# Kernel optimization log

Hardware: AMD Instinct MI355X
Metric: run time of the kernel (lower is better)

## Reference

```python
import jax
import jax.numpy as jnp
from jax import lax

D_MODEL = 1024
BATCH = 4
SEQ = 8192
DEPTH = 2

CTX_LEN = 256
GRID_W = 64
N_BRANCH = 3
BRANCH_W = 512
MLA_HEADS = 8
MLA_NOPE = 64
MLA_ROPE = 32
MLA_QK = MLA_NOPE + MLA_ROPE
MLA_V = BRANCH_W // MLA_HEADS
MLA_Q_LORA = 256
MLA_KV_LORA = 128
GLA_HEADS = 4
GLA_DK = (D_MODEL // 2) // GLA_HEADS
GLA_DV = BRANCH_W // GLA_HEADS
GLA_GATE_RANK = 16
GLA_GATE_NORMALIZER = 16.0
RET_HEADS = 4
RET_DK = BRANCH_W // RET_HEADS
RET_DV = BRANCH_W // RET_HEADS
D_FF = 2816
CONV_W = 3
CHUNK = 64
Q_BLOCK = 128
ROPE_THETA = 10000.0
RET_THETA = 10000.0
EPS = 1e-6
F32 = jnp.float32

IN_LAYOUT = (
    ('mla_q', MLA_Q_LORA),
    ('mla_kv', MLA_KV_LORA),
    ('mla_kr', MLA_ROPE),
    ('gla_q', GLA_HEADS * GLA_DK),
    ('gla_k', GLA_HEADS * GLA_DK),
    ('gla_v', GLA_HEADS * GLA_DV),
    ('gla_g', GLA_HEADS * GLA_DV),
    ('gla_rf', GLA_GATE_RANK),
    ('gla_rb', GLA_GATE_RANK),
    ('ret_q', RET_HEADS * RET_DK),
    ('ret_k', RET_HEADS * RET_DK),
    ('ret_v', RET_HEADS * RET_DV),
    ('ret_g', RET_HEADS * RET_DV),
    ('gate_mla', D_MODEL),
    ('gate_gla', D_MODEL),
    ('gate_ret', D_MODEL),
)
N_IN = sum(width for _, width in IN_LAYOUT)
CTX_SIDE = ('mla_kv', 'mla_kr', 'gla_k', 'gla_v', 'gla_rf', 'gla_rb', 'ret_k', 'ret_v')
QUERY_SIDE = ('mla_q', 'gla_q', 'gla_g', 'ret_q', 'ret_g', 'gate_mla', 'gate_gla', 'gate_ret')


def rms_norm(x, w=None):
    x32 = x.astype(F32)
    y = x32 * lax.rsqrt(jnp.mean(x32 * x32, axis=-1, keepdims=True) + EPS)
    if w is not None:
        y = y * w.astype(F32)
    return y.astype(x.dtype)


def modulate(x, shift, scale):
    return x * (1 + scale) + shift


def split_heads(t, n_heads):
    b, s, _ = t.shape
    return t.reshape(b, s, n_heads, -1).transpose(0, 2, 1, 3)


def merge_heads(t):
    b, h, s, d = t.shape
    return t.transpose(0, 2, 1, 3).reshape(b, s, h * d)


def in_proj(a, w, names):
    out, start = {}, 0
    for name, width in IN_LAYOUT:
        if name in names:
            out[name] = a @ w[:, start:start + width]
        start += width
    return out


def rope_tables(pos, dim, theta):
    inv = theta ** (-jnp.arange(dim // 2, dtype=F32) * 2.0 / dim)
    ang = pos.astype(F32)[:, None] * inv[None, :]
    return jnp.cos(ang), jnp.sin(ang)


def retention_tables(pos):
    inv = 1.0 / (RET_THETA ** jnp.linspace(0.0, 1.0, RET_DK // 2, dtype=F32))
    ang = pos.astype(F32)[:, None] * inv[None, :]
    return jnp.cos(ang), jnp.sin(ang)


def rotate_half(x, cos, sin):
    n = x.shape[-1] // 2
    x1, x2 = x[..., :n], x[..., n:]
    return jnp.concatenate([x1 * cos - x2 * sin, x1 * sin + x2 * cos], axis=-1).astype(x.dtype)


def axial_rope(x, tabs):
    cos_r, sin_r, cos_c, sin_c = tabs
    half = x.shape[-1] // 2
    return jnp.concatenate([rotate_half(x[..., :half], cos_r, sin_r),
                            rotate_half(x[..., half:], cos_c, sin_c)], axis=-1)


def mla_rope(t, tabs):
    if tabs is None:
        return t
    return jnp.concatenate([t[..., :MLA_NOPE], axial_rope(t[..., MLA_NOPE:], tabs)], axis=-1)


def mla_queries(cq, q_norm_a, w_qb, q_norm, tabs):
    q = split_heads(rms_norm(cq, q_norm_a) @ w_qb, MLA_HEADS)
    return mla_rope(rms_norm(q, q_norm), tabs)


def mla_keys_values(ckv, kr, kv_norm_a, w_kvb, k_norm, tabs):
    kv = split_heads(rms_norm(ckv, kv_norm_a) @ w_kvb, MLA_HEADS)
    b, h, t, _ = kv.shape
    k_rope = jnp.broadcast_to(kr[:, None], (b, h, t, MLA_ROPE))
    k = rms_norm(jnp.concatenate([kv[..., :MLA_NOPE], k_rope], axis=-1), k_norm)
    return mla_rope(k, tabs), kv[..., MLA_NOPE:]


def attend(q, k, v):
    s = jnp.einsum('bhqd,bhkd->bhqk', q, k, preferred_element_type=F32) * (MLA_QK ** -0.5)
    p = jax.nn.softmax(s, axis=-1).astype(v.dtype)
    return jnp.einsum('bhqk,bhkd->bhqd', p, v)


def blocked_attend(q, k, v):
    b, h, s, d = q.shape
    qb = jnp.moveaxis(q.reshape(b, h, s // Q_BLOCK, Q_BLOCK, d), 2, 0)
    ob = lax.map(lambda qi: attend(qi, k, v), qb)
    return jnp.moveaxis(ob, 0, 2).reshape(b, h, s, v.shape[-1])


def chunk_mask(inclusive):
    idx = jnp.arange(CHUNK)
    return idx[:, None] >= idx[None, :] if inclusive else idx[:, None] > idx[None, :]


def gla_chunk_scan(q, k, v, log_a, s0, inclusive):
    b_, h, t, dk = k.shape
    dv = v.shape[-1]
    n = t // CHUNK
    kc = k.reshape(b_, h, n, CHUNK, dk).astype(F32)
    vc = v.reshape(b_, h, n, CHUNK, dv).astype(F32)
    cum = jnp.cumsum(log_a.reshape(b_, h, n, CHUNK, dk).astype(F32), axis=3)
    cum_last = cum[:, :, :, -1]
    inc = jnp.einsum('bhnjd,bhnjv->bhndv', kc * jnp.exp(cum_last[:, :, :, None] - cum), vc)

    def step(s, xs):
        decay, u = xs
        return decay[..., None] * s + u, s

    s_final, s_start = lax.scan(step, s0, (jnp.moveaxis(jnp.exp(cum_last), 2, 0), jnp.moveaxis(inc, 2, 0)))
    if q is None:
        return None, s_final
    s_start = jnp.moveaxis(s_start, 0, 2)
    q_dec = q.reshape(b_, h, n, CHUNK, dk).astype(F32) * jnp.exp(cum)
    att = jnp.einsum('bhnid,bhnjd->bhnij', q_dec, kc * jnp.exp(-cum))
    att = jnp.where(chunk_mask(inclusive), att, 0.0)
    o = jnp.einsum('bhnij,bhnjv->bhniv', att, vc) + jnp.einsum('bhnid,bhndv->bhniv', q_dec, s_start)
    return o.reshape(b_, h, t, dv).astype(v.dtype), s_final


def ret_chunk_scan(q, k, v, log_g, s0, inclusive):
    b_, h, t, dk = k.shape
    dv = v.shape[-1]
    n = t // CHUNK
    idx = jnp.arange(CHUNK, dtype=F32)
    lg = log_g.astype(F32)
    kc = k.reshape(b_, h, n, CHUNK, dk).astype(F32)
    vc = v.reshape(b_, h, n, CHUNK, dv).astype(F32)
    zeta = jnp.exp((CHUNK - 1 - idx)[None, :] * lg[:, None])
    inc = jnp.einsum('bhnjd,bhnjv->bhndv', kc * zeta[None, :, None, :, None], vc)
    g_chunk = jnp.exp(CHUNK * lg)[None, :, None, None]

    def step(s, u):
        return g_chunk * s + u, s

    s_final, s_start = lax.scan(step, s0, jnp.moveaxis(inc, 2, 0))
    if q is None:
        return None, s_final
    s_start = jnp.moveaxis(s_start, 0, 2)
    mask = chunk_mask(inclusive)
    rel = jnp.where(mask, idx[:, None] - idx[None, :], 0.0)
    dmat = jnp.where(mask[None], jnp.exp(rel[None] * lg[:, None, None]), 0.0)
    xi = jnp.exp((idx + 1.0)[None, :] * lg[:, None])
    qc = q.reshape(b_, h, n, CHUNK, dk).astype(F32)
    att = jnp.einsum('bhnid,bhnjd->bhnij', qc, kc) * dmat[None, :, None]
    o = (jnp.einsum('bhnij,bhnjv->bhniv', att, vc)
         + jnp.einsum('bhnid,bhndv->bhniv', qc, s_start) * xi[None, :, None, :, None])
    return o.reshape(b_, h, t, dv).astype(v.dtype), s_final


def scan_both_directions(chunk_fn, q, k, v, dec_f, dec_b, s_f, s_b, per_token_decay):
    rev = lambda t: None if t is None else jnp.flip(t, axis=2)
    o_f, s_f = chunk_fn(q, k, v, dec_f, s_f, True)
    o_b, s_b = chunk_fn(rev(q), rev(k), rev(v), rev(dec_b) if per_token_decay else dec_b, s_b, False)
    o = None if q is None else o_f + rev(o_b)
    return o, s_f, s_b


def gla_log_decay(r, w2, b):
    return jax.nn.log_sigmoid((r @ w2 + b).astype(F32)) / GLA_GATE_NORMALIZER


def gated_head_norm(o, g, w):
    return merge_heads(rms_norm(o, w)).astype(g.dtype) * jax.nn.silu(g)


def gated_merge(ys, gs, b_gate, w_branch, w_out):
    out = None
    for n in range(N_BRANCH):
        term = jax.nn.sigmoid(gs[n] + b_gate[n]) * (ys[n] @ w_branch[n])
        out = term if out is None else out + term
    return out @ w_out


def token_mixers(a, ac, need_ctx, lat_tabs, ret_lat_tabs, ret_ctx_tabs, w_in, b_gate,
                 mla_q_norm_a, mla_w_qb, mla_kv_norm_a, mla_w_kvb, mla_q_norm, mla_k_norm,
                 gla_w_gk2, gla_b_gk, gla_o_norm, ret_decay, w_branch, w_out):
    bsz = a.shape[0]
    p = in_proj(a, w_in, CTX_SIDE + QUERY_SIDE)
    pc = in_proj(ac, w_in, CTX_SIDE + QUERY_SIDE if need_ctx else CTX_SIDE)

    k_c, v_c = mla_keys_values(pc['mla_kv'], pc['mla_kr'], mla_kv_norm_a, mla_w_kvb, mla_k_norm, None)
    k_l, v_l = mla_keys_values(p['mla_kv'], p['mla_kr'], mla_kv_norm_a, mla_w_kvb, mla_k_norm, lat_tabs)
    q_l = mla_queries(p['mla_q'], mla_q_norm_a, mla_w_qb, mla_q_norm, lat_tabs)
    y_mla = merge_heads(blocked_attend(q_l, jnp.concatenate([k_c, k_l], axis=2),
                                       jnp.concatenate([v_c, v_l], axis=2)))

    def gla_inputs(z, with_q):
        q = split_heads(z['gla_q'], GLA_HEADS) * (GLA_DK ** -0.5) if with_q else None
        k = split_heads(z['gla_k'], GLA_HEADS)
        v = split_heads(z['gla_v'], GLA_HEADS)
        la_f = split_heads(gla_log_decay(z['gla_rf'], gla_w_gk2[0], gla_b_gk[0]), GLA_HEADS)
        la_b = split_heads(gla_log_decay(z['gla_rb'], gla_w_gk2[1], gla_b_gk[1]), GLA_HEADS)
        return q, k, v, la_f, la_b

    zg = jnp.zeros((bsz, GLA_HEADS, GLA_DK, GLA_DV), F32)
    o_gc, sg_f, sg_b = scan_both_directions(gla_chunk_scan, *gla_inputs(pc, need_ctx), zg, zg, True)
    o_gl, _, _ = scan_both_directions(gla_chunk_scan, *gla_inputs(p, True), sg_f, sg_b, True)
    y_gla = gated_head_norm(o_gl, p['gla_g'], gla_o_norm)

    log_g = -jnp.exp(ret_decay.astype(F32))

    def ret_inputs(z, tabs, with_q):
        q = rotate_half(split_heads(z['ret_q'], RET_HEADS), *tabs) if with_q else None
        k = rotate_half(split_heads(z['ret_k'], RET_HEADS), *tabs) * (RET_DK ** -0.5)
        v = split_heads(z['ret_v'], RET_HEADS)
        return q, k, v

    zr = jnp.zeros((bsz, RET_HEADS, RET_DK, RET_DV), F32)
    o_rc, sr_f, sr_b = scan_both_directions(ret_chunk_scan, *ret_inputs(pc, ret_ctx_tabs, need_ctx),
                                            log_g[0], log_g[1], zr, zr, False)
    o_rl, _, _ = scan_both_directions(ret_chunk_scan, *ret_inputs(p, ret_lat_tabs, True),
                                      log_g[0], log_g[1], sr_f, sr_b, False)
    y_ret = gated_head_norm(o_rl, p['ret_g'], None)

    y = gated_merge((y_mla, y_gla, y_ret), (p['gate_mla'], p['gate_gla'], p['gate_ret']),
                    b_gate, w_branch, w_out)
    if not need_ctx:
        return y, None
    q_c = mla_queries(pc['mla_q'], mla_q_norm_a, mla_w_qb, mla_q_norm, None)
    y_c = gated_merge((merge_heads(attend(q_c, k_c, v_c)),
                       gated_head_norm(o_gc, pc['gla_g'], gla_o_norm),
                       gated_head_norm(o_rc, pc['ret_g'], None)),
                      (pc['gate_mla'], pc['gate_gla'], pc['gate_ret']), b_gate, w_branch, w_out)
    return y, y_c

# ... rest of the reference not shown
```

## Files before the change

kernel.hip:

```cpp
#include <hip/hip_runtime.h>
#include <hip/hip_bf16.h>
#include <hip/hip_cooperative_groups.h>
#include <cstdio>
#include <cstdint>
namespace cg = cooperative_groups;
#define DI __device__ __forceinline__
#define LAS __attribute__((address_space(3)))
namespace pg8 {
#define PG8_LAS __attribute__((address_space(3)))
typedef unsigned short bf16_t;
typedef short bf16x8 __attribute__((ext_vector_type(8)));
typedef float f32x4 __attribute__((ext_vector_type(4)));
typedef unsigned u32x4 __attribute__((ext_vector_type(4)));
constexpr int BM = 256, BK = 64, HALF = 128, HTB = HALF * BK * 2  , STAGE_BYTES = 8 * HTB, NXCD = 8, WGM = 8;

__host__ __device__ __forceinline__ int lds_byte(int r, int c) { const int st = (r >> 4) * 2 + (c >> 5), rr = r & 15, cc = c & 31, ob = rr * 64 + cc * 2; return st * 1024 + (ob ^ (((ob >> 9) & 1) << 5)); }
__host__ __device__ __forceinline__ void stage_rc(int b, int& R, int& C) { const int st = b / 1024, sb = b % 1024, swz = sb ^ (((sb >> 9) & 1) << 5); R = (st >> 1) * 16 + swz / 64; C = (st & 1) * 32 + (swz % 64) / 2; }
__host__ __device__ __forceinline__ int perm32(int rho) { const int n = rho >> 4, i = rho & 15; return 8 * (i >> 2) + 4 * n + (i & 3); }

struct Unit { int pm, pn; };
struct Gemm { const bf16_t* A; const bf16_t* Bt; int M, N, K, lda; };

struct StaticOrder {
    int nM, nN, nwg, G, c;
// ... 531 lines not shown
    if (pm >= TL / 256) return;
    bf16_t* ACT = (bf16_t*)(P.ws + WS_G); const float* HALO = (const float*)(P.ws + WS_U);
    const float* wdw = P.in[I_WDW] + (size_t)l * 3 * DFF;
    for (int c = threadIdx.x; c < 2 * DFF; c += NTHREADS) {
        const int which = c >= DFF, ch = which ? c - DFF : c;
        if (which == 0) {
            if ((pm & 31) == 0) continue;
            const float* hf = HALO + ((size_t)pm * 6 + 0) * DFF + ch; const float g_prev = HALO[((size_t)(pm - 1) * 6 + 3) * DFF + ch];
            ACT[(size_t)(pm * 256) * DFF + ch] = f2bf(gelu_gate(hf[DFF] + wdw[ch] * g_prev, hf[2 * DFF]));
        } else {
            if ((pm & 31) == 31) continue;
            const float* hl = HALO + ((size_t)pm * 6 + 3) * DFF + ch; const float g_next = HALO[((size_t)(pm + 1) * 6 + 0) * DFF + ch];
            ACT[(size_t)(pm * 256 + 255) * DFF + ch] = f2bf(gelu_gate(hl[DFF] + wdw[2 * DFF + ch] * g_next, hl[2 * DFF]));
        }
    }
}
DI void phase_convfix_mine(const Params& P, int l, int M) {
    pg8::StaticOrder S; S.init(M, 1024, (int)gridDim.x, (int)blockIdx.x);
    pg8::Unit u; int prev = -1;
    for (int i = 0; S.next(i, u); ++i) { if (u.pm != prev) convfix_tile(P, l, u.pm); prev = u.pm; }
    asm volatile("s_waitcnt vmcnt(0)" ::: "memory");
    __syncthreads();
}
template <int MODE>
DI void run_gemm(LAS unsigned char* lds, const bf16_t* A, int lda, const bf16_t* Bt, int M, int N, int K, const Epi<MODE>& E) {
    int Kop = K; if (K < 512) asm volatile("" : "+s"(Kop));
    pg8::Gemm g{A, Bt, M, N, Kop, lda}; pg8::StaticOrder S; S.init(M, N, (int)gridDim.x, (int)blockIdx.x);
    pg8::gemm_phase<Epi<MODE>, pg8::StaticOrder, true, true>((PG8_LAS unsigned char*)lds, g, S, E);
}
DI void run_gemm_ffnconv(LAS unsigned char* lds, const bf16_t* A, const bf16_t* Bt, int M, const EpiFfnConv& E) {
    pg8::Gemm g{A, Bt, M, 5632, 1024, 1024}; pg8::StaticOrder S; S.init(M, 5632, (int)gridDim.x, (int)blockIdx.x);
    pg8::gemm_phase<EpiFfnConv, pg8::StaticOrder, true, true>((PG8_LAS unsigned char*)lds, g, S, E);
}

DI void phase_qkpost(const Params& P, int l, LAS unsigned* lmax, const bool probe = false) {
    const int tid = threadIdx.x, wave = tid >> 6, lane = tid & 63, gw = blockIdx.x * NWAVES + wave, ngw = gridDim.x * NWAVES;
    const bf16_t* __restrict__ SM = (const bf16_t*)(P.ws + WS_SM); bf16_t* __restrict__ Q = (bf16_t*)(P.ws + WS_Q); bf16_t* __restrict__ K = (bf16_t*)(P.ws + WS_K); bf16_t* __restrict__ V = (bf16_t*)(P.ws + WS_V);
    const f32x2* __restrict__ ROPE = (const f32x2*)(P.ws + WS_ROPE);
    const float* qn = P.in[I_QN] + l * 96; const float* kn = P.in[I_KN] + l * 96;
    const int s = lane & 7, h = lane >> 3;
    float qnw[12], knw[12];
#pragma unroll
    for (int i = 0; i < 8; ++i) { qnw[i] = qn[8 * s + i]; knw[i] = kn[8 * s + i]; }
#pragma unroll
    for (int i = 0; i < 4; ++i) { qnw[8 + i] = qn[64 + 4 * s + i]; knw[8 + i] = kn[64 + 4 * s + i]; }
    const bool second = (s & 2) != 0;
// ... 123 lines not shown
#pragma unroll
        for (int r = 0; r < 4; ++r) {
            float a0[8], a1[8], a2[8], uu[8], o[8];
            unpack8(g[r], a0); unpack8(g[r + 1], a1); unpack8(g[r + 2], a2); unpack8(u[r], uu);
#pragma unroll
            for (int k = 0; k < 8; ++k) {
                const float x = w0[k] * a0[k] + w1[k] * a1[k] + w2[k] * a2[k] + bb[k];
                const float t2 = 1.5957691216057308f * (x + 0.044715f * x * x * x);
                o[k] = x / (1.f + __expf(-t2)) * uu[k];
            }
            *(u32x4*)(U + (size_t)(m0 + r) * DFF + c) = pack8(o);
        }
    }
}

namespace att {
constexpr int NW = 8, QBLK = 32, KVBLK = 64;
constexpr float SCALE = 0.10206207261596575f;
constexpr float THR = 8.f;
constexpr int SHM_V = 64 * 128 * 2, SHM_K = 64 * 256, SHM_ATTN = 2 * SHM_V + 2 * SHM_K + NW * 64 * 4;
#define KSWZ(row, colB) ((row) * 256 + ((colB) ^ (((row) & 7) << 4)))
#define SBAR() __builtin_amdgcn_sched_barrier(0)
DI int crow(int r, int hi) { return (r & 3) + 8 * (r >> 2) + 4 * hi; }
DI unsigned cvtpk(float lo, float hi) { unsigned r; asm volatile("v_cvt_pk_bf16_f32 %0, %1, %2" : "=v"(r) : "v"(lo), "v"(hi)); return r; }
DI bf16x8 ld8(const bf16_t* p) { return *reinterpret_cast<const bf16x8*>(p); }

constexpr float THR2 = 11.5f;
DI void partialSM(f32x16& p0, f32x16& p1, float& m_reg, float& mn, float& alpha) {
  float pmax = p0[0]; for (int r = 1; r < 16; ++r) pmax = fmaxf(pmax, p0[r]); for (int r = 0; r < 16; ++r) pmax = fmaxf(pmax, p1[r]);
  { auto rr = __builtin_amdgcn_permlane32_swap(__float_as_uint(pmax), __float_as_uint(pmax), false, false);
    pmax = fmaxf(__uint_as_float(rr[0]), __uint_as_float(rr[1])); }
  if (__builtin_expect(__all(pmax - m_reg <= THR2), 1)) { mn = m_reg; alpha = 1.f; }
  else { mn = fmaxf(m_reg, pmax); alpha = __builtin_amdgcn_exp2f(m_reg - mn); m_reg = mn; }
  for (int r = 0; r < 16; ++r) p0[r] -= mn; for (int r = 0; r < 16; ++r) p1[r] -= mn;
  for (int r = 0; r < 16; ++r) p0[r] = __builtin_amdgcn_exp2f(p0[r]);
}
DI void partialSM_fix(f32x16& p0) { for (int r = 0; r < 16; ++r) p0[r] = __builtin_amdgcn_exp2f(p0[r]); }
DI void finishSM(f32x16& p0, f32x16& p1, float alpha, float& l_reg, bf16x8& pa0, bf16x8& pa1, bf16x8& pa2, bf16x8& pa3) {
  for (int r = 0; r < 16; ++r) p1[r] = __builtin_amdgcn_exp2f(p1[r]);
  float ps = 0; for (int r = 0; r < 16; ++r) ps += p0[r]; for (int r = 0; r < 16; ++r) ps += p1[r];
  { auto rr = __builtin_amdgcn_permlane32_swap(__float_as_uint(ps), __float_as_uint(ps), false, false);
    ps = __uint_as_float(rr[0]) + __uint_as_float(rr[1]); }
  l_reg = l_reg * alpha + ps;
#define PK4(P, BASE, OUT) do { unsigned a0 = cvtpk(P[BASE + 0], P[BASE + 1]), a1 = cvtpk(P[BASE + 2], P[BASE + 3]);   \
    unsigned b0 = cvtpk(P[BASE + 4], P[BASE + 5]), b1 = cvtpk(P[BASE + 6], P[BASE + 7]);                              \
    auto r0 = __builtin_amdgcn_permlane32_swap(a0, b0, false, false); auto r1 = __builtin_amdgcn_permlane32_swap(a1, b1, false, false); \
    u32x4 w = {r0[0], r1[0], r0[1], r1[1]}; OUT = *reinterpret_cast<bf16x8*>(&w); } while (0)
// ... 27 lines not shown
  od = __builtin_amdgcn_mfma_f32_32x32x16_bf16(pa3, PK(l3, h3), od, 0, 0, 0);
#undef PK
}
DI void pv_d0(f32x16* o, int vb, bf16x8 pa0, bf16x8 pa1, bf16x8 pa2, bf16x8 pa3) {
  pv_one<0>(o[0], vb, pa0, pa1, pa2, pa3); pv_one<1>(o[1], vb, pa0, pa1, pa2, pa3);
}

template <bool FIX>
DI void attn_unit(const bf16_t* Qg, bf16_t* Og, int ldo, const bf16_t* Kg, const bf16_t* Vg, int qrow0, int h, int ctxrow0, int latrow0, int NT, char* lds, float bound) {
  const int tid = threadIdx.x, wid = tid >> 6, lane = tid & 63, r32 = lane & 31, hi = lane >> 5;
  char* V_lds = lds; char* K_lds = lds + 2 * SHM_V;
  float* ws = (float*)(lds + 2 * SHM_V + 2 * SHM_K) + wid * 64; float* li_l = ws; float* al_l = ws + 32;
  float m_reg = -1e30f, l_reg = 0; f32x16 o[2] = {}; bf16x8 qr[6];
  const f32x16 init = {}; (void)bound;
  const bf16_t* Qw = Qg + (size_t)(qrow0 + wid * QBLK + r32) * 768;
#pragma unroll
  for (int d0 = 0; d0 < 6; ++d0) qr[d0] = ld8(Qw + (d0 < 4 ? 64 * h + 16 * d0 + 8 * hi : 512 + 32 * h + 16 * (d0 - 4) + 8 * hi));
  const int vr = tid >> 3, vc = tid & 7, vst = v_st(vr, 8 * vc), vcol = 64 * h + 8 * vc;
  const int c0 = tid, c1 = 512 + (tid & 255);
  const int kr0 = c0 / 12, kc0 = c0 % 12, kr1 = c1 / 12, kc1 = c1 % 12;
  const int kcol0 = kc0 < 8 ? 64 * h + 8 * kc0 : 512 + 32 * h + 8 * (kc0 - 8), kcol1 = kc1 < 8 ? 64 * h + 8 * kc1 : 512 + 32 * h + 8 * (kc1 - 8);
  const int kst0 = KSWZ(kr0, kc0 * 16), kst1 = KSWZ(kr1, kc1 * 16);
  const int vb0 = (int)(uintptr_t)V_lds + v_rd_base(lane);
  struct { bf16x8 vs0, ks0, ks1; } sr_[2];
#define TROW(j) ((j) < 4 ? ctxrow0 + 64 * (j) : latrow0 + 64 * ((j) - 4))
#define SLOAD(i, j) do { const int rb_ = TROW(j); sr_[i].vs0 = ld8(Vg + (size_t)(rb_ + vr) * 512 + vcol); \
    sr_[i].ks0 = ld8(Kg + (size_t)(rb_ + kr0) * 768 + kcol0); sr_[i].ks1 = ld8(Kg + (size_t)(rb_ + kr1) * 768 + kcol1); } while (0)
#define SWRITE(b, i) do { *(bf16x8*)(V_lds + (b) * SHM_V + vst) = sr_[i].vs0; \
    *(bf16x8*)(K_lds + (b) * SHM_K + kst0) = sr_[i].ks0; *(bf16x8*)(K_lds + (b) * SHM_K + kst1) = sr_[i].ks1; } while (0)
#define SWAIT() asm volatile("s_waitcnt vmcnt(3)" ::: "memory")
#define PSM(p0_, p1_, mn_, al_) do { if (FIX) { partialSM_fix(p0_); al_ = 1.f; } else partialSM(p0_, p1_, m_reg, mn_, al_); } while (0)
#define RESC(a) do { if (!FIX) if (__any((a) < 1.f)) { if (hi == 0) al_l[r32] = (a); asm volatile("s_waitcnt lgkmcnt(0)" ::: "memory"); \
    for (int d = 0; d < 2; ++d) for (int r = 0; r < 16; ++r) o[d][r] *= al_l[crow(r, hi)]; } } while (0)
  f32x16 pA0, pA1, pB0, pB1; float mnA, mnB, alA, alB; bf16x8 pa0, pa1, pa2, pa3;
  constexpr int SE = 0, SO = 1;
  SLOAD(SE, 0); asm volatile("s_waitcnt vmcnt(0)" ::: "memory"); SWRITE(0, SE); __syncthreads();
  qkt<FIX>(pA0, pA1, K_lds, qr, r32, hi, init); PSM(pA0, pA1, mnA, alA);
  SLOAD(SO, 1); if (2 < NT) SLOAD(SE, 2);
  SWAIT(); SWRITE(1, SO); __syncthreads();
  for (int j = 1; j + 1 < NT; j += 2) {
    SBAR(); qkt<FIX>(pB0, pB1, K_lds + SHM_K, qr, r32, hi, init);
    finishSM(pA0, pA1, alA, l_reg, pa0, pa1, pa2, pa3); SBAR();
    SLOAD(SO, j + 2); SBAR();
    pv_d0(o, vb0, pa0, pa1, pa2, pa3); PSM(pB0, pB1, mnB, alB);
    __syncthreads(); SWAIT(); SWRITE(0, SE);
    RESC(alB); __syncthreads();
    SBAR(); qkt<FIX>(pA0, pA1, K_lds, qr, r32, hi, init);
    finishSM(pB0, pB1, alB, l_reg, pa0, pa1, pa2, pa3); SBAR();
    if (j + 3 < NT) SLOAD(SE, j + 3); SBAR();
    pv_d0(o, vb0 + SHM_V, pa0, pa1, pa2, pa3); PSM(pA0, pA1, mnA, alA);
    __syncthreads(); SWAIT(); SWRITE(1, SO);
    RESC(alA); __syncthreads();
// ... 58 lines not shown
DI void phase_scan(const Params& P, int l, char* lds, const int pass) {
    using namespace scn;
    const int tid = threadIdx.x, wid = tid >> 6, lane = tid & 63, r32 = lane & 31, hi = lane >> 5;
    const bf16_t* R4 = (const bf16_t*)(P.ws + WS_R4); const bf16_t* SM = (const bf16_t*)(P.ws + WS_SM);
    bf16_t* UST = (bf16_t*)(P.ws + WS_WT + US_OFF); float* DLG = (float*)(P.ws + WS_WT + DL_OFF);
    const int nitems = pass == 1 ? 192 : 256;
    for (int item = blockIdx.x; item < nitems; item += gridDim.x) {
        bool gla; int seg, g;
        if (pass == 1) { gla = item < 128; if (gla) { seg = item & 3; g = item >> 2; } else { seg = (item - 128) & 1; g = (item - 128) >> 1; } }
        else { gla = item < 160; if (gla) { seg = item % 5; g = item / 5; } else { seg = (item - 160) % 3; g = (item - 160) / 3; } }
        const int dir = g & 1, hh = (g >> 1) & 3, b = g >> 3, hd = hh + (gla ? 0 : 4);
        const int uidx0 = gla ? g * 4 : 128 + g * 2;
        const int n0 = gla ? seg * 26 + (seg < 2 ? seg : 2) : 44 * seg, nlen = gla ? (seg < 2 ? 27 : 26) : 44;
        const int qcol = gla ? hh * 128 : 1536 + hh * 128, kcol = gla ? 512 + hh * 128 : 2048 + hh * 128, vcol = (gla ? 1024 : 2560) + hh * 128;
        bf16_t* Od = (bf16_t*)(P.ws + (dir ? WS_OB : WS_OF)); const int ocol = hd * 128;
        const int pti = wid >> 2, pdj = wid & 3, pd = 32 * pdj + r32;
        const int vt = wid >> 1, dt0 = 2 * (wid & 1);
        bf16x8 w2h = {0, 0, 0, 0, 0, 0, 0, 0}, w2l = {0, 0, 0, 0, 0, 0, 0, 0}; float bias = 0.f, lg = 0.f;
        if (gla) { const float* W2 = P.in[I_GK2] + (size_t)(l * 2 + dir) * 16 * 512 + hh * 128 + pd;
#pragma unroll
            for (int j = 0; j < 8; ++j) { const float w = W2[(8 * hi + j) * 512]; const unsigned u = __float_as_uint(w) & 0xffff0000u; const float res = w - __uint_as_float(u);
                w2h[j] = (short)(u >> 16); w2l[j] = (short)(__float_as_uint(res) >> 16); }
            bias = P.in[I_BGK][(l * 2 + dir) * 512 + hh * 128 + pd]; }
        else lg = -expf(P.in[I_RDEC][(l * 2 + dir) * 4 + hh]);
        f32x16 S0 = {}, S1 = {}; float clsum = 0.f;
        __syncthreads();
        if (pass == 2) {
            for (int sp = 0; sp < seg; ++sp) {
                const bf16_t* U = UST + (size_t)(uidx0 + sp) * 16384; const float* DL = DLG + (size_t)(uidx0 + sp) * 128;
                const float e0 = __expf(DL[32 * dt0 + r32]), e1 = __expf(DL[32 * (dt0 + 1) + r32]);
#pragma unroll
                for (int r = 0; r < 16; ++r) { const int v = 32 * vt + crow(r, hi);
                    S0[r] = S0[r] * e0 + bf2f(U[v * 128 + 32 * dt0 + r32]); S1[r] = S1[r] * e1 + bf2f(U[v * 128 + 32 * (dt0 + 1) + r32]); }
            }
#pragma unroll
            for (int r = 0; r < 16; ++r) { const int v = 32 * vt + crow(r, hi);
                *(bf16_t*)(lds + ST + v * 272 + (32 * dt0 + r32) * 2) = f2bf(S0[r]); *(bf16_t*)(lds + ST + v * 272 + (32 * (dt0 + 1) + r32) * 2) = f2bf(S1[r]); }
            { const int i = tid >> 4, j = 32 + (tid & 15) * 2; *(unsigned*)(lds + PM + i * 144 + j * 2) = 0u; }
        }
        u32x4 pq0 = {0u, 0u, 0u, 0u}, pq1 = pq0, pk0, pk1, pr = pq0, pv0, pv1;
#define ROWBASE(n) (dir == 0 ? ((n) < 4 ? TL + b * CTX + 64 * (n) : b * SEQ + 64 * ((n) - 4)) : ((n) < 4 ? TL + b * CTX + 64 * (3 - (n)) : b * SEQ + 64 * (127 - ((n) - 4))))
#define SC_LOADQK(n) do { const int rb_ = ROWBASE(n); \
        if (pass == 2) { pq0 = *(const u32x4*)(R4 + (size_t)(rb_ + (tid >> 4)) * 3072 + qcol + 8 * (tid & 15)); pq1 = *(const u32x4*)(R4 + (size_t)(rb_ + 32 + (tid >> 4)) * 3072 + qcol + 8 * (tid & 15)); } \
        pk0 = *(const u32x4*)(R4 + (size_t)(rb_ + (tid >> 4)) * 3072 + kcol + 8 * (tid & 15)); pk1 = *(const u32x4*)(R4 + (size_t)(rb_ + 32 + (tid >> 4)) * 3072 + kcol + 8 * (tid & 15)); \
        if (tid < 128) pr = *(const u32x4*)(SM + (size_t)(rb_ + (tid >> 1)) * 512 + 416 + dir * 16 + 8 * (tid & 1)); } while (0)
#define SC_LOADV(n) do { const int rb_ = ROWBASE(n); \
        pv0 = *(const u32x4*)(R4 + (size_t)(rb_ + lane) * 3072 + vcol + 8 * wid); pv1 = *(const u32x4*)(R4 + (size_t)(rb_ + lane) * 3072 + vcol + 64 + 8 * wid); } while (0)
#define SC_STOREQK() do { if (pass == 2) { *(u32x4*)(lds + RQ + sr0 * 256 + (tid & 15) * 16) = pq0; *(u32x4*)(lds + RQ + sr1 * 256 + (tid & 15) * 16) = pq1; } \
        *(u32x4*)(lds + RK + sr0 * 256 + (tid & 15) * 16) = pk0; *(u32x4*)(lds + RK + sr1 * 256 + (tid & 15) * 16) = pk1; \
        if (tid < 128) *(u32x4*)(lds + RR + srr * 32 + (tid & 1) * 16) = pr; } while (0)
        const int sr0 = dir ? 63 - (tid >> 4) : (tid >> 4), sr1 = dir ? 31 - (tid >> 4) : 32 + (tid >> 4);
        const int srr = dir ? 63 - (tid >> 1) : (tid >> 1), svi = dir ? 63 - lane : lane;
        SC_LOADQK(n0); SC_STOREQK(); SC_LOADQK(n0 + 1); SC_LOADV(n0);
        for (int n = n0; n < n0 + nlen; ++n) {
            int r32v = r32, hiv = hi; asm volatile("" : "+v"(r32v), "+v"(hiv));
            SC_BAR();
            { char* vb = lds + VT + (8 * wid) * 144 + svi * 2;
              const unsigned w0[4] = {pv0.x, pv0.y, pv0.z, pv0.w}, w1[4] = {pv1.x, pv1.y, pv1.z, pv1.w};
#pragma unroll
              for (int e = 0; e < 4; ++e) { *(bf16_t*)(vb + (2 * e) * 144) = (bf16_t)(w0[e] & 0xffffu); *(bf16_t*)(vb + (2 * e + 1) * 144) = (bf16_t)(w0[e] >> 16);
                  *(bf16_t*)(vb + (64 + 2 * e) * 144) = (bf16_t)(w1[e] & 0xffffu); *(bf16_t*)(vb + (64 + 2 * e + 1) * 144) = (bf16_t)(w1[e] >> 16); }
              if (n + 1 < n0 + nlen) SC_LOADV(n + 1); }
            {
                f32x16 cum; float cl;
                if (gla) {
                    f32x16 la;
                    { const bf16x8 a0 = *(const bf16x8*)(lds + RR + (32 * pti + r32v) * 32 + hiv * 16);
                      la = SMFMA(a0, w2h, (f32x16{})); la = SMFMA(a0, w2l, la); }
                    float ssum = 0.f;
#pragma unroll
                    for (int r = 0; r < 16; ++r) { const float x0 = la[r] + bias;
                        la[r] = (fminf(x0, 0.f) - __logf(1.f + __expf(-fabsf(x0)))) * (1.f / 16.f);
                        ssum += la[r]; }
                    const float cs_own = ssum + __shfl_xor(ssum, 32);
                    if (hiv == 0) *(float*)(lds + CSUM + (pti * 128 + pd) * 4) = cs_own;
                    SC_BAR();
                    const float cs_other = *(const float*)(lds + CSUM + ((1 - pti) * 128 + pd) * 4);
                    cl = cs_own + cs_other;
                    bf16x8 tri0, tri1;
#pragma unroll
                    for (int j = 0; j < 8; ++j) { const int k0 = 8 * (j >> 2) + 4 * hiv + (j & 3);
                        tri0[j] = (short)(r32v >= k0 ? 0x3F80 : 0); tri1[j] = (short)(r32v >= k0 + 16 ? 0x3F80 : 0); }
                    cum = f32x16{};
#pragma unroll
                    for (int st = 0; st < 2; ++st) { bf16x8 h8, l8;
#pragma unroll
                        for (int j = 0; j < 8; ++j) { const float v = la[8 * st + j]; const unsigned u = __float_as_uint(v) & 0xffff0000u; const float res = v - __uint_as_float(u);
                            h8[j] = (short)(u >> 16); l8[j] = (short)(__float_as_uint(res) >> 16); }
                        const bf16x8 am = st ? tri1 : tri0; cum = SMFMA(am, h8, cum); cum = SMFMA(am, l8, cum); }
                    if (pti) {
#pragma unroll
                        for (int r = 0; r < 16; ++r) cum[r] += cs_other; }
                    __builtin_amdgcn_sched_barrier(0);
                } else {
#pragma unroll
                    for (int r = 0; r < 16; ++r) cum[r] = (float)(32 * pti + crow(r, hiv) + 1) * lg;
                    cl = 64.f * lg;
                }
                clsum += cl;
                {
                    const int ibase = 32 * pti + 4 * hiv; const float ecl = __expf(cl);
                    const char* rqb = lds + RQ + ibase * 256 + pd * 2; const char* rkb = lds + RK + ibase * 256 + pd * 2;
                    char* qdb = lds + QD + ibase * 272 + pd * 2; char* knb = lds + KN + ibase * 272 + pd * 2; char* keb = lds + KET + pd * 144 + ibase * 2;
                    if (pass == 2) {
#pragma unroll
                        for (int r = 0; r < 16; ++r) { const int cr = (r & 3) + 8 * (r >> 2);
                            const float c = cum[r]; const float e1 = __expf(c), e2 = __expf(-c);
                            const float q = bf2f(*(const bf16_t*)(rqb + cr * 256)), k = bf2f(*(const bf16_t*)(rkb + cr * 256));
                            const float kn = k * e2;
                            *(bf16_t*)(qdb + cr * 272) = f2bf(q * e1);
                            *(bf16_t*)(knb + cr * 272) = f2bf(kn);
                            *(bf16_t*)(keb + cr * 2) = f2bf(kn * ecl);
                            if ((r & 3) == 3) { asm volatile("" ::: "memory"); } }
                    } else {
#pragma unroll
                        for (int r = 0; r < 16; ++r) { const int cr = (r & 3) + 8 * (r >> 2);
                            const float k = bf2f(*(const bf16_t*)(rkb + cr * 256));
                            *(bf16_t*)(keb + cr * 2) = f2bf(k * __expf(cl - cum[r]));
                            if ((r & 3) == 3) { asm volatile("" ::: "memory"); } }
                    }
                    if (pti == 0 && hiv == 0) *(float*)(lds + DEC + pd * 4) = ecl;
                }
            }
            SC_BAR();
            if (n + 1 < n0 + nlen) { SC_STOREQK(); if (n + 2 < n0 + nlen) SC_LOADQK(n + 2); }
            f32x16 oacc = {};
            if (pass == 2) {
                if (wid < 3) {
                    const int ti = (wid + 1) >> 1, tj = wid >> 1; f32x16 T0 = {};
#pragma unroll
                    for (int kk = 0; kk < 8; ++kk) { const bf16x8 a = *(const bf16x8*)(lds + QD + (32 * ti + r32v) * 272 + (16 * kk + 8 * hiv) * 2), bb = *(const bf16x8*)(lds + KN + (32 * tj + r32v) * 272 + (16 * kk + 8 * hiv) * 2);
                        T0 = SMFMA(a, bb, T0); }
#pragma unroll
                    for (int r = 0; r < 16; ++r) { const int cr = (r & 3) + 8 * (r >> 2); const int ib = 32 * ti + 4 * hiv, j = 32 * tj + r32v; int jm = j - (dir ? 0 : 1) - ib; asm volatile("" : "+v"(jm));
                        *(bf16_t*)(lds + PM + ib * 144 + j * 2 + cr * 144) = f2bf(cr > jm ? T0[r] : 0.f); }
                }
                { const int ti = wid >> 2, vj = wid & 3;
#pragma unroll
                  for (int kk = 0; kk < 8; ++kk) { const bf16x8 a = *(const bf16x8*)(lds + QD + (32 * ti + r32v) * 272 + (16 * kk + 8 * hiv) * 2), bb = *(const bf16x8*)(lds + ST + (32 * vj + r32v) * 272 + (16 * kk + 8 * hiv) * 2);
                      oacc = SMFMA(a, bb, oacc); } }
            }
// ... 16 lines not shown
#pragma unroll
                  for (int r = 0; r < 16; ++r) { const int i = 32 * ti + crow(r, hiv), row = rb + (dir ? 63 - i : i);
                      Od[(size_t)row * 1024 + ocol + 32 * vj + r32v] = f2bf(oacc[r]); } }
#pragma unroll
                for (int r = 0; r < 16; ++r) { const int cr = (r & 3) + 8 * (r >> 2); char* stb = lds + ST + (32 * vt + 4 * hiv) * 272 + (32 * dt0 + r32v) * 2;
                    *(bf16_t*)(stb + cr * 272) = f2bf(S0[r]); *(bf16_t*)(stb + cr * 272 + 64) = f2bf(S1[r]); }
            }
        }
        if (pass == 1) {
            bf16_t* U = UST + (size_t)(uidx0 + seg) * 16384;
#pragma unroll
            for (int r = 0; r < 16; ++r) { const int v = 32 * vt + crow(r, hi);
                U[v * 128 + 32 * dt0 + r32] = f2bf(S0[r]); U[v * 128 + 32 * (dt0 + 1) + r32] = f2bf(S1[r]); }
            if (pti == 0 && hi == 0) DLG[(size_t)(uidx0 + seg) * 128 + pd] = clsum;
        }
#undef ROWBASE
#undef SC_LOADQK
#undef SC_LOADV
#undef SC_STOREQK
    }
    __syncthreads();
}

constexpr int PH_PER_LAYER = 14, N_PHASES = 1 + 2 * PH_PER_LAYER;
#ifndef PHEN
#define PHEN(q) 1
#endif
#ifdef PROBE_GEMM
#define REPG for (int rep_ = 0; rep_ < 2; ++rep_)
#else
#define REPG
#endif
#ifdef PROBE_EW
#define REPE for (int rep_ = 0; rep_ < 2; ++rep_)
#else
#define REPE
#endif
#define PH(k) if (lo <= (k) && (k) < hi && ((k) == lo || (xcd_barrier(xbar), true)))
template <int l>
DI void layer_program(const Params& P, int lo, int hi, LAS unsigned char* lds, unsigned char* lds_raw, const XcdBarrier& xbar) {
    constexpr int base = 1 + PH_PER_LAYER * l;
    constexpr int Mlat = (l == 0) ? TA : TL;
#define WSP(T, off) ((T*)(P.ws + (off)))
#define MODL (WSP(const float, WS_MOD) + (size_t)l * 5 * 6144)
#define HIN_L ((l == 0) ? P.in[I_X] : (const float*)P.out)
#define HIN_C ((l == 0) ? P.in[I_CTX] : WSP(const float, WS_HC))
    PH(base + 0) if (PHEN(0)) REPE { if (blockIdx.x == 0 && threadIdx.x < 64) WSP(unsigned, WS_QKM)[threadIdx.x] = 0u;
        phase_norm(HIN_L, HIN_C, P.in[I_N1W] + l * DM, MODL, 0, 1, WSP(bf16_t, WS_A), TA); if (l > 0) phase_wconv_mixer(P, l, lds); }
    PH(base + 1) if (PHEN(1)) { Epi<EM_INPROJ> E{}; E.O0 = WSP(bf16_t, WS_R4); E.O1 = WSP(bf16_t, WS_SM); E.fa = WSP(const float, WS_ROT); run_gemm<EM_INPROJ>(lds, WSP(bf16_t, WS_A), 1024, WSP(bf16_t, WS_WT) + WT_IN, TA, 3584, 1024, E); }
    PH(base + 2) if (PHEN(6)) phase_scan(P, l, (char*)lds_raw, 1);
    PH(base + 3) if (PHEN(6)) phase_scan(P, l, (char*)lds_raw, 2);
    PH(base + 4) if (PHEN(2)) REPG { { Epi<EM_PLAIN> E{}; E.O0 = WSP(bf16_t, WS_Q); E.ld0 = 768; run_gemm<EM_PLAIN>(lds, WSP(bf16_t, WS_SM), 512, WSP(bf16_t, WS_WT) + WT_QB, TA, 768, 256, E); }
                  { Epi<EM_KV> E2{}; E2.O0 = WSP(bf16_t, WS_K); E2.O1 = WSP(bf16_t, WS_V); run_gemm<EM_KV>(lds, WSP(bf16_t, WS_SM) + 256, 512, WSP(bf16_t, WS_WT) + WT_KVB, TA, 1024, 128, E2); } }
    PH(base + 5) if (PHEN(3)) {
#ifdef PROBE_EW
        phase_qkpost(P, l, (LAS unsigned*)lds, true);
#endif
        phase_qkpost(P, l, (LAS unsigned*)lds); }
    PH(base + 6) if (PHEN(4)) phase_attention(P, l, (char*)lds_raw, WSP(bf16_t, WS_Q), 768);
    PH(base + 7) if (PHEN(7)) {
#ifdef PROBE_EW
        phase_scanpost(P, l, Mlat, true);
#endif
        phase_scanpost(P, l, Mlat); }
    PH(base + 8) if (PHEN(8)) { Epi<EM_GATES> E{}; E.O0 = WSP(bf16_t, WS_R4); E.O1 = WSP(bf16_t, WS_OF); E.fa = P.in[I_BGATE] + (size_t)l * 3072; run_gemm<EM_GATES>(lds, WSP(bf16_t, WS_A), 1024, WSP(bf16_t, WS_WT) + WT_IN + (size_t)3584 * 1024, Mlat, 4096, 1024, E); }
    PH(base + 9) if (PHEN(9)) REPG {
        { Epi<EM_BRANCH> E{}; E.O0 = WSP(bf16_t, WS_OB); E.Gsrc = WSP(bf16_t, WS_R4); E.ipar = 0; run_gemm<EM_BRANCH>(lds, WSP(bf16_t, WS_Q), 768, WSP(bf16_t, WS_WT) + WT_BR, Mlat, 1024, 512, E); }
        { Epi<EM_BRANCH> E{}; E.O0 = WSP(bf16_t, WS_OB); E.Gsrc = WSP(bf16_t, WS_R4) + 1024; E.ipar = 1; run_gemm<EM_BRANCH>(lds, WSP(bf16_t, WS_OF), 1024, WSP(bf16_t, WS_WT) + WT_BR + (size_t)1024 * 512, Mlat, 1024, 512, E); }
        { Epi<EM_BRANCH> E{}; E.O0 = WSP(bf16_t, WS_OB); E.Gsrc = WSP(bf16_t, WS_R4) + 2048; E.ipar = 2; run_gemm<EM_BRANCH>(lds, WSP(bf16_t, WS_OF) + 512, 1024, WSP(bf16_t, WS_WT) + WT_BR + (size_t)2048 * 512, Mlat, 1024, 512, E); } }
    PH(base + 10) if (PHEN(10)) { Epi<EM_RES> E{}; E.fa = MODL; E.ipar = 2; E.hin_l = HIN_L; E.hin_c = HIN_C; E.hout_l = P.out; E.hout_c = WSP(float, WS_HC);
                   run_gemm<EM_RES>(lds, WSP(bf16_t, WS_OB), 1024, WSP(bf16_t, WS_WT) + WT_OUT, Mlat, 1024, 1024, E); }
    PH(base + 11) if (PHEN(11)) REPE { phase_norm(P.out, WSP(const float, WS_HC), P.in[I_N2W] + l * DM, MODL, 3, 4, WSP(bf16_t, WS_A), Mlat); phase_wconv_ffn(P, l, lds); }
    PH(base + 12) if (PHEN(12)) { EpiFfnConv E{}; E.ACT = WSP(bf16_t, WS_G); E.HALO = WSP(float, WS_U); E.wdw = P.in[I_WDW] + (size_t)l * 3 * DFF; E.bdw = P.in[I_BDW] + (size_t)l * DFF; E.X = (LAS float*)(lds + 131072);
                   run_gemm_ffnconv(lds, WSP(bf16_t, WS_A), WSP(bf16_t, WS_WT) + WT_F1, Mlat, E); }
    PH(base + 13) if (PHEN(14)) { phase_convfix_mine(P, l, Mlat); Epi<EM_RES> E{}; E.fa = MODL; E.ipar = 5; E.hin_l = P.out; E.hin_c = WSP(const float, WS_HC); E.hout_l = P.out; E.hout_c = WSP(float, WS_HC);
                   run_gemm<EM_RES>(lds, WSP(bf16_t, WS_G), DFF, WSP(bf16_t, WS_WT) + WT_F2, Mlat, 1024, DFF, E); }
}
__global__ void __launch_bounds__(NTHREADS, 2) fwd_kernel(Params P) {
    extern __shared__ __attribute__((aligned(16))) unsigned char lds_raw[];
    LAS unsigned char* lds = (LAS unsigned char*)lds_raw;
    cg::grid_group grid = cg::this_grid();
    const int lo = P.ph_lo, hi = P.ph_hi;
    Params* G = (Params*)(P.ws + WS_PAR + (size_t)blockIdx.x * 256);
    if (threadIdx.x == 0) {
#pragma unroll
        for (int i = 0; i < 26; ++i) G->in[i] = P.in[i];
        G->out = P.out; G->ws = P.ws; G->ph_lo = lo; G->ph_hi = hi;
    }
    __syncthreads();
    asm volatile("" ::: "memory");
    const Params& Q = *G;
    if (threadIdx.x < 4) ((LAS unsigned*)(lds + LDS_BARW))[threadIdx.x] = 0u;
    __syncthreads();
    const XcdBarrier xbar = xcd_barrier_post((unsigned*)(P.ws + WS_BAR), (volatile LAS unsigned*)(lds + LDS_BARW));
    if (lo < 0) grid.sync();
    PH(0) REPE { phase_prologue(Q, lds); __syncthreads(); phase_wconv_mixer(Q, 0, lds); __syncthreads(); }
    layer_program<0>(Q, lo, hi, lds, lds_raw, xbar);
    layer_program<1>(Q, lo, hi, lds, lds_raw, xbar);
// ... 37 lines not shown
```

Measured before the change: 6.101 ms.

## Fuse scan post-processing into gates GEMM epilogue and switch scan exps to exp2

Removes the separate scan-post phase and folds its per-head RMS normalization, output-norm weighting and SiLU gating into a new gates GEMM epilogue, with row sums reduced through LDS. This saves one grid-wide phase and barrier plus a separate pass over the branch buffers. Separately, the scan's log-decays are prescaled by log2(e) so native exp2 replaces expf, the attention K staging skips an out-of-range second load for threads 256 and above, and an s_nop is inserted before the packed bf16 convert. The fused epilogue adds global reloads and a block barrier inside the GEMM epilogue.

After: 6.062 ms. About the same (-0.6%).

```diff
diff --git a/kernel.hip b/kernel.hip
--- a/kernel.hip
+++ b/kernel.hip
@@ -577,6 +577,59 @@
     asm volatile("s_waitcnt vmcnt(0)" ::: "memory");
     __syncthreads();
 }
+
+struct EpiGates {
+    static constexpr bool PERM = true, AFTER_DRAIN = false;
+    bf16_t* G3; bf16_t* OF; const bf16_t* OB; const float* bgate; const float* gon; LAS float* RS;
+    DI void operator()(const pg8::f32x4 (&acc)[2][2][4][2], const pg8::Unit& u, int wr, int wc, int fr, int fq) const {
+        if (u.pn < 4) {
+#pragma unroll
+            for (int ai = 0; ai < 2; ++ai)
+#pragma unroll
+                for (int m = 0; m < 4; ++m) { const int lr = ai * 128 + wr * 64 + m * 16 + fr, row = u.pm * 256 + lr;
+#pragma unroll
+                    for (int bj = 0; bj < 2; ++bj) { const int col = u.pn * 256 + bj * 128 + wc * 32 + 8 * fq;
+                        float a[8], b[8]; unpack8(*(const u32x4*)(OF + (size_t)row * 1024 + col), a); unpack8(*(const u32x4*)(OB + (size_t)row * 1024 + col), b);
+                        float ss = 0.f;
+#pragma unroll
+                        for (int k = 0; k < 8; ++k) { const float o = a[k] + b[k]; ss += o * o; }
+                        ss += __shfl_xor(ss, 16); ss += __shfl_xor(ss, 32);
+                        if (fq == 0) RS[(lr * 2 + bj) * 4 + wc] = ss; } }
+            asm volatile("s_waitcnt lgkmcnt(0)" ::: "memory"); __builtin_amdgcn_s_barrier(); asm volatile("" ::: "memory");
+#pragma unroll
+            for (int ai = 0; ai < 2; ++ai)
+#pragma unroll
+                for (int m = 0; m < 4; ++m) { const int lr = ai * 128 + wr * 64 + m * 16 + fr, row = u.pm * 256 + lr;
+#pragma unroll
+                    for (int bj = 0; bj < 2; ++bj) { const int col = u.pn * 256 + bj * 128 + wc * 32 + 8 * fq, hd = 2 * u.pn + bj, cw = wc * 32 + 8 * fq;
+                        bf16_t* p = OF + (size_t)row * 1024 + col;
+                        float a[8], b[8]; unpack8(*(const u32x4*)p, a); unpack8(*(const u32x4*)(OB + (size_t)row * 1024 + col), b);
+                        const f32x4 t = *(const LAS f32x4*)(RS + (lr * 2 + bj) * 4);
+                        const float rstd = rsqrtf(((t[0] + t[1]) + (t[2] + t[3])) * (1.f / 128.f) + EPS);
+                        float f[8];
+#pragma unroll
+                        for (int k = 0; k < 8; ++k) { const float g = acc[ai][bj][m][k >> 2][k & 3]; const float w = hd < 4 ? gon[cw + k] : 1.f;
+                            f[k] = (a[k] + b[k]) * rstd * w * g * sigmoidf_(g); }
+                        *(u32x4*)p = pack8(f); } }
+        } else {
+#pragma unroll
+            for (int ai = 0; ai < 2; ++ai)
+#pragma unroll
+                for (int m = 0; m < 4; ++m) { const int row = u.pm * 256 + ai * 128 + wr * 64 + m * 16 + fr;
+#pragma unroll
+                    for (int bj = 0; bj < 2; ++bj) { const int cc = u.pn * 256 + bj * 128 + wc * 32 + 8 * fq - 1024;
+                        const f32x4 b0 = *(const f32x4*)(bgate + cc), b1 = *(const f32x4*)(bgate + cc + 4);
+                        float f[8];
+#pragma unroll
+                        for (int k = 0; k < 8; ++k) f[k] = sigmoidf_(acc[ai][bj][m][k >> 2][k & 3] + (k < 4 ? b0[k & 3] : b1[k & 3]));
+                        *(u32x4*)(G3 + (size_t)row * 3072 + cc) = pack8(f); } }
+        }
+    }
+};
+DI void run_gemm_gates(LAS unsigned char* lds, const bf16_t* A, const bf16_t* Bt, int M, const EpiGates& E) {
+    pg8::Gemm g{A, Bt, M, 4096, 1024, 1024}; pg8::StaticOrder S; S.init(M, 4096, (int)gridDim.x, (int)blockIdx.x);
+    pg8::gemm_phase<EpiGates, pg8::StaticOrder, true, true>((PG8_LAS unsigned char*)lds, g, S, E);
+}
 template <int MODE>
 DI void run_gemm(LAS unsigned char* lds, const bf16_t* A, int lda, const bf16_t* Bt, int M, int N, int K, const Epi<MODE>& E) {
     int Kop = K; if (K < 512) asm volatile("" : "+s"(Kop));
@@ -746,7 +799,7 @@
 #define KSWZ(row, colB) ((row) * 256 + ((colB) ^ (((row) & 7) << 4)))
 #define SBAR() __builtin_amdgcn_sched_barrier(0)
 DI int crow(int r, int hi) { return (r & 3) + 8 * (r >> 2) + 4 * hi; }
-DI unsigned cvtpk(float lo, float hi) { unsigned r; asm volatile("v_cvt_pk_bf16_f32 %0, %1, %2" : "=v"(r) : "v"(lo), "v"(hi)); return r; }
+DI unsigned cvtpk(float lo, float hi) { unsigned r; asm volatile("s_nop 0\n\tv_cvt_pk_bf16_f32 %0, %1, %2" : "=v"(r) : "v"(lo), "v"(hi)); return r; }
 DI bf16x8 ld8(const bf16_t* p) { return *reinterpret_cast<const bf16x8*>(p); }
 
 constexpr float THR2 = 11.5f;
@@ -820,12 +873,12 @@
   const int kcol0 = kc0 < 8 ? 64 * h + 8 * kc0 : 512 + 32 * h + 8 * (kc0 - 8), kcol1 = kc1 < 8 ? 64 * h + 8 * kc1 : 512 + 32 * h + 8 * (kc1 - 8);
   const int kst0 = KSWZ(kr0, kc0 * 16), kst1 = KSWZ(kr1, kc1 * 16);
   const int vb0 = (int)(uintptr_t)V_lds + v_rd_base(lane);
-  struct { bf16x8 vs0, ks0, ks1; } sr_[2];
+  struct { bf16x8 vs0, ks0, ks1; } sr_[2] = {};
 #define TROW(j) ((j) < 4 ? ctxrow0 + 64 * (j) : latrow0 + 64 * ((j) - 4))
 #define SLOAD(i, j) do { const int rb_ = TROW(j); sr_[i].vs0 = ld8(Vg + (size_t)(rb_ + vr) * 512 + vcol); \
-    sr_[i].ks0 = ld8(Kg + (size_t)(rb_ + kr0) * 768 + kcol0); sr_[i].ks1 = ld8(Kg + (size_t)(rb_ + kr1) * 768 + kcol1); } while (0)
+    sr_[i].ks0 = ld8(Kg + (size_t)(rb_ + kr0) * 768 + kcol0); if (tid < 256) sr_[i].ks1 = ld8(Kg + (size_t)(rb_ + kr1) * 768 + kcol1); } while (0)
 #define SWRITE(b, i) do { *(bf16x8*)(V_lds + (b) * SHM_V + vst) = sr_[i].vs0; \
-    *(bf16x8*)(K_lds + (b) * SHM_K + kst0) = sr_[i].ks0; *(bf16x8*)(K_lds + (b) * SHM_K + kst1) = sr_[i].ks1; } while (0)
+    *(bf16x8*)(K_lds + (b) * SHM_K + kst0) = sr_[i].ks0; if (tid < 256) *(bf16x8*)(K_lds + (b) * SHM_K + kst1) = sr_[i].ks1; } while (0)
 #define SWAIT() asm volatile("s_waitcnt vmcnt(3)" ::: "memory")
 #define PSM(p0_, p1_, mn_, al_) do { if (FIX) { partialSM_fix(p0_); al_ = 1.f; } else partialSM(p0_, p1_, m_reg, mn_, al_); } while (0)
 #define RESC(a) do { if (!FIX) if (__any((a) < 1.f)) { if (hi == 0) al_l[r32] = (a); asm volatile("s_waitcnt lgkmcnt(0)" ::: "memory"); \
@@ -930,13 +983,13 @@
             for (int j = 0; j < 8; ++j) { const float w = W2[(8 * hi + j) * 512]; const unsigned u = __float_as_uint(w) & 0xffff0000u; const float res = w - __uint_as_float(u);
                 w2h[j] = (short)(u >> 16); w2l[j] = (short)(__float_as_uint(res) >> 16); }
             bias = P.in[I_BGK][(l * 2 + dir) * 512 + hh * 128 + pd]; }
-        else lg = -expf(P.in[I_RDEC][(l * 2 + dir) * 4 + hh]);
+        else lg = -expf(P.in[I_RDEC][(l * 2 + dir) * 4 + hh]) * 1.4426950408889634f;
         f32x16 S0 = {}, S1 = {}; float clsum = 0.f;
         __syncthreads();
         if (pass == 2) {
             for (int sp = 0; sp < seg; ++sp) {
                 const bf16_t* U = UST + (size_t)(uidx0 + sp) * 16384; const float* DL = DLG + (size_t)(uidx0 + sp) * 128;
-                const float e0 = __expf(DL[32 * dt0 + r32]), e1 = __expf(DL[32 * (dt0 + 1) + r32]);
+                const float e0 = __builtin_amdgcn_exp2f(DL[32 * dt0 + r32]), e1 = __builtin_amdgcn_exp2f(DL[32 * (dt0 + 1) + r32]);
 #pragma unroll
                 for (int r = 0; r < 16; ++r) { const int v = 32 * vt + crow(r, hi);
                     S0[r] = S0[r] * e0 + bf2f(U[v * 128 + 32 * dt0 + r32]); S1[r] = S1[r] * e1 + bf2f(U[v * 128 + 32 * (dt0 + 1) + r32]); }
@@ -978,7 +1031,7 @@
                     float ssum = 0.f;
 #pragma unroll
                     for (int r = 0; r < 16; ++r) { const float x0 = la[r] + bias;
-                        la[r] = (fminf(x0, 0.f) - __logf(1.f + __expf(-fabsf(x0)))) * (1.f / 16.f);
+                        la[r] = (fminf(x0, 0.f) - __logf(1.f + __expf(-fabsf(x0)))) * (1.4426950408889634f / 16.f);
                         ssum += la[r]; }
                     const float cs_own = ssum + __shfl_xor(ssum, 32);
                     if (hiv == 0) *(float*)(lds + CSUM + (pti * 128 + pd) * 4) = cs_own;
@@ -1007,13 +1060,13 @@
                 }
                 clsum += cl;
                 {
-                    const int ibase = 32 * pti + 4 * hiv; const float ecl = __expf(cl);
+                    const int ibase = 32 * pti + 4 * hiv; const float ecl = __builtin_amdgcn_exp2f(cl);
                     const char* rqb = lds + RQ + ibase * 256 + pd * 2; const char* rkb = lds + RK + ibase * 256 + pd * 2;
                     char* qdb = lds + QD + ibase * 272 + pd * 2; char* knb = lds + KN + ibase * 272 + pd * 2; char* keb = lds + KET + pd * 144 + ibase * 2;
                     if (pass == 2) {
 #pragma unroll
                         for (int r = 0; r < 16; ++r) { const int cr = (r & 3) + 8 * (r >> 2);
-                            const float c = cum[r]; const float e1 = __expf(c), e2 = __expf(-c);
+                            const float c = cum[r]; const float e1 = __builtin_amdgcn_exp2f(c), e2 = __builtin_amdgcn_exp2f(-c);
                             const float q = bf2f(*(const bf16_t*)(rqb + cr * 256)), k = bf2f(*(const bf16_t*)(rkb + cr * 256));
                             const float kn = k * e2;
                             *(bf16_t*)(qdb + cr * 272) = f2bf(q * e1);
@@ -1024,7 +1077,7 @@
 #pragma unroll
                         for (int r = 0; r < 16; ++r) { const int cr = (r & 3) + 8 * (r >> 2);
                             const float k = bf2f(*(const bf16_t*)(rkb + cr * 256));
-                            *(bf16_t*)(keb + cr * 2) = f2bf(k * __expf(cl - cum[r]));
+                            *(bf16_t*)(keb + cr * 2) = f2bf(k * __builtin_amdgcn_exp2f(cl - cum[r]));
                             if ((r & 3) == 3) { asm volatile("" ::: "memory"); } }
                     }
                     if (pti == 0 && hiv == 0) *(float*)(lds + DEC + pd * 4) = ecl;
@@ -1087,7 +1140,7 @@
     __syncthreads();
 }
 
-constexpr int PH_PER_LAYER = 14, N_PHASES = 1 + 2 * PH_PER_LAYER;
+constexpr int PH_PER_LAYER = 13, N_PHASES = 1 + 2 * PH_PER_LAYER;
 #ifndef PHEN
 #define PHEN(q) 1
 #endif
@@ -1123,22 +1176,18 @@
 #endif
         phase_qkpost(P, l, (LAS unsigned*)lds); }
     PH(base + 6) if (PHEN(4)) phase_attention(P, l, (char*)lds_raw, WSP(bf16_t, WS_Q), 768);
-    PH(base + 7) if (PHEN(7)) {
-#ifdef PROBE_EW
-        phase_scanpost(P, l, Mlat, true);
-#endif
-        phase_scanpost(P, l, Mlat); }
-    PH(base + 8) if (PHEN(8)) { Epi<EM_GATES> E{}; E.O0 = WSP(bf16_t, WS_R4); E.O1 = WSP(bf16_t, WS_OF); E.fa = P.in[I_BGATE] + (size_t)l * 3072; run_gemm<EM_GATES>(lds, WSP(bf16_t, WS_A), 1024, WSP(bf16_t, WS_WT) + WT_IN + (size_t)3584 * 1024, Mlat, 4096, 1024, E); }
-    PH(base + 9) if (PHEN(9)) REPG {
+    PH(base + 7) if (PHEN(8)) { EpiGates E{}; E.G3 = WSP(bf16_t, WS_R4); E.OF = WSP(bf16_t, WS_OF); E.OB = WSP(const bf16_t, WS_OB); E.bgate = P.in[I_BGATE] + (size_t)l * 3072; E.gon = P.in[I_GON] + l * 128; E.RS = (LAS float*)(lds + 131072);
+                   run_gemm_gates(lds, WSP(bf16_t, WS_A), WSP(bf16_t, WS_WT) + WT_IN + (size_t)3584 * 1024, Mlat, E); }
+    PH(base + 8) if (PHEN(9)) REPG {
         { Epi<EM_BRANCH> E{}; E.O0 = WSP(bf16_t, WS_OB); E.Gsrc = WSP(bf16_t, WS_R4); E.ipar = 0; run_gemm<EM_BRANCH>(lds, WSP(bf16_t, WS_Q), 768, WSP(bf16_t, WS_WT) + WT_BR, Mlat, 1024, 512, E); }
         { Epi<EM_BRANCH> E{}; E.O0 = WSP(bf16_t, WS_OB); E.Gsrc = WSP(bf16_t, WS_R4) + 1024; E.ipar = 1; run_gemm<EM_BRANCH>(lds, WSP(bf16_t, WS_OF), 1024, WSP(bf16_t, WS_WT) + WT_BR + (size_t)1024 * 512, Mlat, 1024, 512, E); }
         { Epi<EM_BRANCH> E{}; E.O0 = WSP(bf16_t, WS_OB); E.Gsrc = WSP(bf16_t, WS_R4) + 2048; E.ipar = 2; run_gemm<EM_BRANCH>(lds, WSP(bf16_t, WS_OF) + 512, 1024, WSP(bf16_t, WS_WT) + WT_BR + (size_t)2048 * 512, Mlat, 1024, 512, E); } }
-    PH(base + 10) if (PHEN(10)) { Epi<EM_RES> E{}; E.fa = MODL; E.ipar = 2; E.hin_l = HIN_L; E.hin_c = HIN_C; E.hout_l = P.out; E.hout_c = WSP(float, WS_HC);
+    PH(base + 9) if (PHEN(10)) { Epi<EM_RES> E{}; E.fa = MODL; E.ipar = 2; E.hin_l = HIN_L; E.hin_c = HIN_C; E.hout_l = P.out; E.hout_c = WSP(float, WS_HC);
                    run_gemm<EM_RES>(lds, WSP(bf16_t, WS_OB), 1024, WSP(bf16_t, WS_WT) + WT_OUT, Mlat, 1024, 1024, E); }
-    PH(base + 11) if (PHEN(11)) REPE { phase_norm(P.out, WSP(const float, WS_HC), P.in[I_N2W] + l * DM, MODL, 3, 4, WSP(bf16_t, WS_A), Mlat); phase_wconv_ffn(P, l, lds); }
-    PH(base + 12) if (PHEN(12)) { EpiFfnConv E{}; E.ACT = WSP(bf16_t, WS_G); E.HALO = WSP(float, WS_U); E.wdw = P.in[I_WDW] + (size_t)l * 3 * DFF; E.bdw = P.in[I_BDW] + (size_t)l * DFF; E.X = (LAS float*)(lds + 131072);
+    PH(base + 10) if (PHEN(11)) REPE { phase_norm(P.out, WSP(const float, WS_HC), P.in[I_N2W] + l * DM, MODL, 3, 4, WSP(bf16_t, WS_A), Mlat); phase_wconv_ffn(P, l, lds); }
+    PH(base + 11) if (PHEN(12)) { EpiFfnConv E{}; E.ACT = WSP(bf16_t, WS_G); E.HALO = WSP(float, WS_U); E.wdw = P.in[I_WDW] + (size_t)l * 3 * DFF; E.bdw = P.in[I_BDW] + (size_t)l * DFF; E.X = (LAS float*)(lds + 131072);
                    run_gemm_ffnconv(lds, WSP(bf16_t, WS_A), WSP(bf16_t, WS_WT) + WT_F1, Mlat, E); }
-    PH(base + 13) if (PHEN(14)) { phase_convfix_mine(P, l, Mlat); Epi<EM_RES> E{}; E.fa = MODL; E.ipar = 5; E.hin_l = P.out; E.hin_c = WSP(const float, WS_HC); E.hout_l = P.out; E.hout_c = WSP(float, WS_HC);
+    PH(base + 12) if (PHEN(14)) { phase_convfix_mine(P, l, Mlat); Epi<EM_RES> E{}; E.fa = MODL; E.ipar = 5; E.hin_l = P.out; E.hin_c = WSP(const float, WS_HC); E.hout_l = P.out; E.hout_c = WSP(float, WS_HC);
                    run_gemm<EM_RES>(lds, WSP(bf16_t, WS_G), DFF, WSP(bf16_t, WS_WT) + WT_F2, Mlat, 1024, DFF, E); }
 }
 __global__ void __launch_bounds__(NTHREADS, 2) fwd_kernel(Params P) {
```
